# Kernel tuning notes

Hardware: AMD Instinct MI355X
Metric: run time of the kernel (lower is better)

The kernel has to match this reference:

```python
"""One inference step of a 2-layer interleaved hybrid decoder (RG-LRU / S5), prompt and sample groups.

Trunk: layer i uses token mixer (i mod 2): 0 -> RG-LRU recurrent block (Griffin/Hawk), 1 -> grouped MIMO
complex-diagonal S5 layer. Every layer: x += post_norm(mixer(pre_norm(x))); x += post_norm(swiglu(pre_norm(x))).
16 learned meta tokens are prepended to each prompt sequence and dropped from y_prompt.

Inputs:
  x_prompt       (BATCH, SEQ, D_MODEL)
  x_sample       (DEC_BATCH, DEC_SEQ, D_MODEL)
  state_lru_h    (N_LRU_LAYERS, DEC_BATCH, D_RNN)              RG-LRU hidden state
  state_lru_conv (N_LRU_LAYERS, DEC_BATCH, CONV_W-1, D_RNN)     last 3 conv-input rows
  state_s5_re    (N_S5_LAYERS, DEC_BATCH, S5_GROUPS, S5_STATE)  Re of S5 state
  state_s5_im    (N_S5_LAYERS, DEC_BATCH, S5_GROUPS, S5_STATE)  Im of S5 state
  followed by the weights.
Output tuple:
  (y_prompt (BATCH, SEQ, D_MODEL), y_sample (DEC_BATCH, DEC_SEQ, D_MODEL),
   new_lru_h_prompt (N_LRU_LAYERS, BATCH, D_RNN), new_lru_conv_prompt (N_LRU_LAYERS, BATCH, CONV_W-1, D_RNN),
   new_s5_re_prompt (N_S5_LAYERS, BATCH, S5_GROUPS, S5_STATE), new_s5_im_prompt (same),
   new_lru_h_sample (N_LRU_LAYERS, DEC_BATCH, D_RNN), new_lru_conv_sample (N_LRU_LAYERS, DEC_BATCH, CONV_W-1, D_RNN),
   new_s5_re_sample (N_S5_LAYERS, DEC_BATCH, S5_GROUPS, S5_STATE), new_s5_im_sample (same))
"""
import math
import jax, jax.numpy as jnp
from jax import lax

D_MODEL = 1024
BATCH = 8
SEQ = 2048
DEPTH = 2
DEC_BATCH = 128
DEC_SEQ = 1

N_MIXERS = 2
N_META = 16
RMS_EPS = 1e-6
D_RNN = -(-4 * D_MODEL // (3 * 128)) * 128
LRU_BLOCKS = 16
LRU_BW = D_RNN // LRU_BLOCKS
CONV_W = 4
LRU_C = 8.0
S5_GROUP = 16
S5_GROUPS = D_MODEL // S5_GROUP
S5_STATE = 64
CHUNK = 128
D_FF = -(-8 * D_MODEL // (3 * 256)) * 256
N_LRU_LAYERS = (DEPTH + N_MIXERS - 1) // N_MIXERS
N_S5_LAYERS = DEPTH // N_MIXERS


def rms_norm(x, g):
    xf = x.astype(jnp.float32)
    y = xf * lax.rsqrt(jnp.mean(xf * xf, axis=-1, keepdims=True) + RMS_EPS)
    return (y * g.astype(jnp.float32)).astype(x.dtype)


def swiglu(x, w_in, w_out):
    gate, up = jnp.split(x @ w_in, 2, axis=-1)
    return (jax.nn.silu(gate) * up) @ w_out


def causal_conv(x, buf, w, b):
    T = x.shape[1]
    xp = jnp.concatenate([buf.astype(x.dtype), x], axis=1)
    y = b + sum(w[k] * xp[:, k:k + T] for k in range(CONV_W))
    return y, xp[:, T:]


def lru_scan(a, b, h0):
    def step(h, ab):
        a_t, b_t = ab
        h = a_t * h + b_t
        return h, h
    h_last, hs = lax.scan(step, h0, (a.swapaxes(0, 1), b.swapaxes(0, 1)))
    return h_last, hs.swapaxes(0, 1)


def rglru_mixer(xn, h0, conv0, w_in, w_conv, b_conv, w_a, b_a, w_x, b_x, lam, w_out):
    B, T, _ = xn.shape
    xb, gb = jnp.split(xn @ w_in, 2, axis=-1)
    xc, conv_new = causal_conv(xb, conv0, w_conv, b_conv)
    xblk = xc.reshape(B, T, LRU_BLOCKS, LRU_BW)
    r = jax.nn.sigmoid(jnp.einsum('bthi,hij->bthj', xblk, w_a).reshape(B, T, D_RNN) + b_a)
    ig = jax.nn.sigmoid(jnp.einsum('bthi,hij->bthj', xblk, w_x).reshape(B, T, D_RNN) + b_x)
    log_a = -LRU_C * r.astype(jnp.float32) * jax.nn.softplus(-lam.astype(jnp.float32))
    a = jnp.exp(log_a)
    b = jnp.sqrt(-jnp.expm1(2.0 * log_a)) * (ig * xc).astype(jnp.float32)
    h_last, hs = lru_scan(a, b, h0.astype(jnp.float32))
    out = (hs.astype(xn.dtype) * jax.nn.gelu(gb)) @ w_out
    return out, h_last, conv_new


def _combine(e1, e2):
    a1, b1 = e1
    a2, b2 = e2
    return a1 * a2, a2 * b1 + b2


def s5_block(h0, u, abar, bbar, c):
    bu = jnp.einsum('btgc,gpc->btgp', u.astype(jnp.complex64), bbar)
    a = jnp.broadcast_to(abar, bu.shape)
    a_cum, h_loc = lax.associative_scan(_combine, (a, bu), axis=1)
    h = h_loc + a_cum * h0[:, None]
    y = jnp.real(jnp.einsum('gcp,btgp->btgc', c, h))
    return h[:, -1], y


def s5_mixer(xn, h0_re, h0_im, lead, lam_re, lam_im, log_dt, b_re, b_im, c_re, c_im, d_skip, w_out):
    B, T, D = xn.shape
    f32 = jnp.float32
    A = lax.complex(lam_re.astype(f32), lam_im.astype(f32))
    dt = jnp.exp(log_dt.astype(f32))[:, None]
    abar = jnp.exp(dt * A)
    bbar = ((abar - 1.0) / A)[:, :, None] * lax.complex(b_re.astype(f32), b_im.astype(f32))
    c = lax.complex(c_re.astype(f32), c_im.astype(f32))
    u = xn.astype(f32).reshape(B, T, S5_GROUPS, S5_GROUP)
    h0 = lax.complex(h0_re.astype(f32), h0_im.astype(f32))
    h, y_lead = s5_block(h0, u[:, :lead], abar, bbar, c)
    ys = [y_lead]
    n_rest = (T - lead) // CHUNK
    if n_rest > 0:
        u_rest = u[:, lead:].reshape(B, n_rest, CHUNK, S5_GROUPS, S5_GROUP).swapaxes(0, 1)
        h, y_rest = lax.scan(lambda hc, uc: s5_block(hc, uc, abar, bbar, c), h, u_rest)
        ys.append(y_rest.swapaxes(0, 1).reshape(B, T - lead, S5_GROUPS, S5_GROUP))
    y = jnp.concatenate(ys, axis=1).reshape(B, T, D) + d_skip.astype(f32) * xn.astype(f32)
    z = jax.nn.gelu(y).astype(xn.dtype)
    za, zb = jnp.split(z @ w_out, 2, axis=-1)
    return za * jax.nn.sigmoid(zb), jnp.real(h), jnp.imag(h)


def setup_inputs(seed: int = 0) -> dict:
    key = jax.random.key(seed)
    ks = jax.random.split(key, 32)
    nrm = jax.random.normal
    f32 = jnp.float32
    L1, L2 = N_LRU_LAYERS, N_S5_LAYERS
    a0 = jax.random.uniform(ks[14], (L1, D_RNN), f32, 0.9, 0.999)
    n_idx = jnp.arange(S5_STATE, dtype=f32)
    return {
        'x_prompt': nrm(ks[0], (BATCH, SEQ, D_MODEL), f32),
        'x_sample': nrm(ks[1], (DEC_BATCH, DEC_SEQ, D_MODEL), f32),
        'state_lru_h': 0.5 * nrm(ks[2], (L1, DEC_BATCH, D_RNN), f32),
        'state_lru_conv': nrm(ks[3], (L1, DEC_BATCH, CONV_W - 1, D_RNN), f32),
        'state_s5_re': 0.5 * nrm(ks[4], (L2, DEC_BATCH, S5_GROUPS, S5_STATE), f32),
        'state_s5_im': 0.5 * nrm(ks[5], (L2, DEC_BATCH, S5_GROUPS, S5_STATE), f32),
        'meta_tokens': nrm(ks[6], (N_META, D_MODEL), f32),
        'norm_gains': 1.0 + 0.1 * nrm(ks[7], (DEPTH, 4, D_MODEL), f32),
        'lru_w_in': nrm(ks[8], (L1, D_MODEL, 2 * D_RNN), f32) * D_MODEL ** -0.5,
        'lru_w_conv': nrm(ks[9], (L1, CONV_W, D_RNN), f32) * CONV_W ** -0.5,
        'lru_b_conv': 0.01 * nrm(ks[10], (L1, D_RNN), f32),
        'lru_w_a': nrm(ks[11], (L1, LRU_BLOCKS, LRU_BW, LRU_BW), f32) * LRU_BW ** -0.5,
        'lru_b_a': 0.1 * nrm(ks[12], (L1, D_RNN), f32),
        'lru_w_x': nrm(ks[13], (L1, LRU_BLOCKS, LRU_BW, LRU_BW), f32) * LRU_BW ** -0.5,
        'lru_b_x': 0.1 * nrm(ks[15], (L1, D_RNN), f32),
        'lru_lambda': jnp.log(a0) - jnp.log1p(-a0),
        'lru_w_out': nrm(ks[16], (L1, D_RNN, D_MODEL), f32) * D_RNN ** -0.5,
        's5_lambda_re': -0.5 + 0.01 * nrm(ks[17], (L2, S5_GROUPS, S5_STATE), f32),
        's5_lambda_im': math.pi * n_idx + 0.01 * nrm(ks[18], (L2, S5_GROUPS, S5_STATE), f32),
        's5_log_dt': jax.random.uniform(ks[19], (L2, S5_GROUPS), f32, math.log(0.001), math.log(0.1)),
        's5_b_re': nrm(ks[20], (L2, S5_GROUPS, S5_STATE, S5_GROUP), f32) * (2 * S5_GROUP) ** -0.5,
        's5_b_im': nrm(ks[21], (L2, S5_GROUPS, S5_STATE, S5_GROUP), f32) * (2 * S5_GROUP) ** -0.5,
        's5_c_re': nrm(ks[22], (L2, S5_GROUPS, S5_GROUP, S5_STATE), f32) * S5_STATE ** -0.5,
        's5_c_im': nrm(ks[23], (L2, S5_GROUPS, S5_GROUP, S5_STATE), f32) * S5_STATE ** -0.5,
        's5_d': nrm(ks[24], (L2, D_MODEL), f32),
        's5_w_out': nrm(ks[25], (L2, D_MODEL, 2 * D_MODEL), f32) * D_MODEL ** -0.5,
        'ffn_w_in': nrm(ks[26], (DEPTH, D_MODEL, 2 * D_FF), f32) * D_MODEL ** -0.5,
        'ffn_w_out': nrm(ks[27], (DEPTH, D_FF, D_MODEL), f32) * D_FF ** -0.5,
    }


def reference(x_prompt, x_sample, state_lru_h, state_lru_conv, state_s5_re, state_s5_im,
              meta_tokens, norm_gains, lru_w_in, lru_w_conv, lru_b_conv, lru_w_a, lru_b_a,
              lru_w_x, lru_b_x, lru_lambda, lru_w_out, s5_lambda_re, s5_lambda_im, s5_log_dt,
              s5_b_re, s5_b_im, s5_c_re, s5_c_im, s5_d, s5_w_out, ffn_w_in, ffn_w_out):
    Bp = x_prompt.shape[0]
    x_p = jnp.concatenate(
        [jnp.broadcast_to(meta_tokens.astype(x_prompt.dtype)[None], (Bp, N_META, D_MODEL)), x_prompt], axis=1)
    x_s = x_sample
    lru_h_p, lru_cv_p, s5_re_p, s5_im_p = [], [], [], []
    lru_h_s, lru_cv_s, s5_re_s, s5_im_s = [], [], [], []
    for i in range(DEPTH):
        g = norm_gains[i]
        j = i // N_MIXERS
        xn_p = rms_norm(x_p, g[0])
        xn_s = rms_norm(x_s, g[0])
        if i % N_MIXERS == 0:
            prm = (lru_w_in[j], lru_w_conv[j], lru_b_conv[j], lru_w_a[j], lru_b_a[j],
                   lru_w_x[j], lru_b_x[j], lru_lambda[j], lru_w_out[j])
            m_p, h_p, cv_p = rglru_mixer(xn_p, jnp.zeros((Bp, D_RNN), jnp.float32),
                                         jnp.zeros((Bp, CONV_W - 1, D_RNN), x_p.dtype), *prm)
            m_s, h_s, cv_s = rglru_mixer(xn_s, state_lru_h[j], state_lru_conv[j], *prm)
            lru_h_p.append(h_p); lru_cv_p.append(cv_p)
            lru_h_s.append(h_s); lru_cv_s.append(cv_s)
        else:
            prm = (s5_lambda_re[j], s5_lambda_im[j], s5_log_dt[j], s5_b_re[j], s5_b_im[j],
                   s5_c_re[j], s5_c_im[j], s5_d[j], s5_w_out[j])
            zeros_state = jnp.zeros((Bp, S5_GROUPS, S5_STATE), jnp.float32)
            m_p, re_p, im_p = s5_mixer(xn_p, zeros_state, zeros_state, N_META, *prm)
            m_s, re_s, im_s = s5_mixer(xn_s, state_s5_re[j], state_s5_im[j], x_s.shape[1], *prm)
            s5_re_p.append(re_p); s5_im_p.append(im_p)
            s5_re_s.append(re_s); s5_im_s.append(im_s)
        x_p = x_p + rms_norm(m_p, g[1])
        x_s = x_s + rms_norm(m_s, g[1])
        x_p = x_p + rms_norm(swiglu(rms_norm(x_p, g[2]), ffn_w_in[i], ffn_w_out[i]), g[3])
        x_s = x_s + rms_norm(swiglu(rms_norm(x_s, g[2]), ffn_w_in[i], ffn_w_out[i]), g[3])
    y_prompt = x_p[:, N_META:]
    y_sample = x_s
    new_lru_h_prompt = jnp.stack(lru_h_p)
    new_lru_conv_prompt = jnp.stack(lru_cv_p)
    new_s5_re_prompt = jnp.stack(s5_re_p)
    new_s5_im_prompt = jnp.stack(s5_im_p)
    new_lru_h_sample = jnp.stack(lru_h_s)
    new_lru_conv_sample = jnp.stack(lru_cv_s)
    new_s5_re_sample = jnp.stack(s5_re_s)
    new_s5_im_sample = jnp.stack(s5_im_s)
    return (y_prompt, y_sample, new_lru_h_prompt, new_lru_conv_prompt, new_s5_re_prompt, new_s5_im_prompt,
            new_lru_h_sample, new_lru_conv_sample, new_s5_re_sample, new_s5_im_sample)
```

## Files before the change

kernel.hip:

```cpp
#include <hip/hip_runtime.h>
#include <cstdio>
#include <cstdint>
namespace pg8 {
#define PG8_LAS __attribute__((address_space(3)))
typedef unsigned short bf16_t;
typedef short bf16x8 __attribute__((ext_vector_type(8)));
typedef float f32x4 __attribute__((ext_vector_type(4)));
typedef unsigned u32x4 __attribute__((ext_vector_type(4)));
constexpr int BM = 256, BK = 64, HALF = 128, HTB = HALF * BK * 2  , STAGE_BYTES = 8 * HTB, NXCD = 8, WGM = 8;

__host__ __device__ __forceinline__ int lds_byte(int r, int c) { const int st = (r >> 4) * 2 + (c >> 5), rr = r & 15, cc = c & 31, ob = rr * 64 + cc * 2; return st * 1024 + (ob ^ (((ob >> 9) & 1) << 5)); }
__host__ __device__ __forceinline__ void stage_rc(int b, int& R, int& C) { const int st = b / 1024, sb = b % 1024, swz = sb ^ (((sb >> 9) & 1) << 5); R = (st >> 1) * 16 + swz / 64; C = (st & 1) * 32 + (swz % 64) / 2; }
__host__ __device__ __forceinline__ int perm32(int rho) { const int n = rho >> 4, i = rho & 15; return 8 * (i >> 2) + 4 * n + (i & 3); }

struct Unit { int pm, pn, koff, ks; };
struct Gemm { const bf16_t* A; const bf16_t* Bt; int M, N, K, ld; };

struct StaticOrder {
    int nM, nN, nwg, G, c;
    __host__ __device__ void init(int M, int N, int G_, int c_) { nM = M / BM; nN = N / BM; nwg = nM * nN; G = G_; c = c_; }
    __host__ __device__ bool next(int i, Unit& u) const {
        const long L = (long)i * G + c; if (L >= nwg) return false;
        int wgid = (int)L; { const int q = nwg / NXCD, r = nwg % NXCD, xcd = wgid % NXCD, off = wgid / NXCD; wgid = (xcd < r ? xcd * (q + 1) : r * (q + 1) + (xcd - r) * q) + off; }
        const int nig = WGM * nN, gid = wgid / nig, fm = gid * WGM, gsz = (nM - fm) < WGM ? (nM - fm) : WGM;
// ... 29 lines not shown
            for (int n = 0; n < 2; ++n) bv[bj][n] = bias ? *(const f32x4*)(bias + bcol0 + bj * HALF + 4 * n) : (f32x4){0.f, 0.f, 0.f, 0.f};
#pragma unroll
        for (int ai = 0; ai < 2; ++ai)
#pragma unroll
            for (int m = 0; m < 4; ++m) { bf16_t* rowp = base + (size_t)(row0 + ai * HALF + m * 16) * ldc + col0;
#pragma unroll
                for (int bj = 0; bj < 2; ++bj) { f32x4 v0 = acc[ai][bj][m][0] + bv[bj][0], v1 = acc[ai][bj][m][1] + bv[bj][1];
                    if (ACT == 1) { f32x2 a = gelu_pk((f32x2){v0[0], v0[1]}), b = gelu_pk((f32x2){v0[2], v0[3]}), c = gelu_pk((f32x2){v1[0], v1[1]}), d = gelu_pk((f32x2){v1[2], v1[3]});
                        v0 = (f32x4){a.x, a.y, b.x, b.y}; v1 = (f32x4){c.x, c.y, d.x, d.y}; }
                    v0 = v0 * sc; v1 = v1 * sc; u32x4 w; w.x = cvt_pk_bf16(v0[0], v0[1]); w.y = cvt_pk_bf16(v0[2], v0[3]); w.z = cvt_pk_bf16(v1[0], v1[1]); w.w = cvt_pk_bf16(v1[2], v1[3]);
                    *(u32x4*)(rowp + bj * HALF) = w; } }
    }
};

__device__ __forceinline__ float gelu_tanh_f(float x) {
    const float u = x * (1.0f + 0.044715f * x * x);
    const float e = __builtin_amdgcn_exp2f(-2.302208198f * u);
    return x * __builtin_amdgcn_rcpf(1.0f + e);
}
__device__ __forceinline__ float sigmoid_f(float x) { return __builtin_amdgcn_rcpf(1.0f + __builtin_amdgcn_exp2f(-1.442695041f * x)); }

struct EpiXG {
    static constexpr bool PERM = true, AFTER_DRAIN = false;
    bf16_t* O;
    __device__ __forceinline__ void operator()(const f32x4 (&acc)[2][2][4][2], const Unit& u, int wr, int wc, int fr, int fq) const {
        const int row0 = u.pm * BM + wr * 64 + fr, col0 = u.pn * BM + wc * 32 + 8 * fq;
#pragma unroll
        for (int ai = 0; ai < 2; ++ai)
#pragma unroll
            for (int m = 0; m < 4; ++m) { bf16_t* rowp = O + (size_t)(row0 + ai * HALF + m * 16) * 2816 + col0;
#pragma unroll
                for (int bj = 0; bj < 2; ++bj) { f32x4 v0 = acc[ai][bj][m][0], v1 = acc[ai][bj][m][1];
                    if (u.pn * BM + bj * HALF >= 1408) {
#pragma unroll
                        for (int j = 0; j < 4; ++j) { v0[j] = gelu_tanh_f(v0[j]); v1[j] = gelu_tanh_f(v1[j]); } }
                    u32x4 w; w.x = cvt_pk_bf16(v0[0], v0[1]); w.y = cvt_pk_bf16(v0[2], v0[3]); w.z = cvt_pk_bf16(v1[0], v1[1]); w.w = cvt_pk_bf16(v1[2], v1[3]);
                    *(u32x4*)(rowp + bj * HALF) = w; } }
    }
};
template <int ACT> struct EpiGated {
    static constexpr bool PERM = true, AFTER_DRAIN = false;
    bf16_t* O; int ldc;
    __device__ __forceinline__ void operator()(const f32x4 (&acc)[2][2][4][2], const Unit& u, int wr, int wc, int fr, int fq) const {
        const int row0 = u.pm * BM + wr * 64 + fr, col0 = u.pn * HALF + wc * 32 + 8 * fq;
#pragma unroll
        for (int ai = 0; ai < 2; ++ai)
#pragma unroll
            for (int m = 0; m < 4; ++m) { bf16_t* rowp = O + (size_t)(row0 + ai * HALF + m * 16) * ldc + col0;
                f32x4 o[2];
#pragma unroll
                for (int n = 0; n < 2; ++n)
#pragma unroll
                    for (int j = 0; j < 4; ++j) { const float a = acc[ai][0][m][n][j], b = acc[ai][1][m][n][j];
                        o[n][j] = (ACT == 0) ? (a * sigmoid_f(a)) * b : a * sigmoid_f(b); }
                u32x4 w; w.x = cvt_pk_bf16(o[0][0], o[0][1]); w.y = cvt_pk_bf16(o[0][2], o[0][3]); w.z = cvt_pk_bf16(o[1][0], o[1][1]); w.w = cvt_pk_bf16(o[1][2], o[1][3]);
                *(u32x4*)rowp = w; }
    }
};
struct EpiPlain {
    static constexpr bool PERM = true, AFTER_DRAIN = false;
    bf16_t* O; int ldc;
    __device__ __forceinline__ void operator()(const f32x4 (&acc)[2][2][4][2], const Unit& u, int wr, int wc, int fr, int fq) const {
        const int row0 = u.pm * BM + wr * 64 + fr, col0 = u.pn * BM + wc * 32 + 8 * fq;
#pragma unroll
        for (int ai = 0; ai < 2; ++ai)
#pragma unroll
            for (int m = 0; m < 4; ++m) { bf16_t* rowp = O + (size_t)(row0 + ai * HALF + m * 16) * ldc + col0;
#pragma unroll
                for (int bj = 0; bj < 2; ++bj) { const f32x4 v0 = acc[ai][bj][m][0], v1 = acc[ai][bj][m][1];
                    u32x4 w; w.x = cvt_pk_bf16(v0[0], v0[1]); w.y = cvt_pk_bf16(v0[2], v0[3]); w.z = cvt_pk_bf16(v1[0], v1[1]); w.w = cvt_pk_bf16(v1[2], v1[3]);
                    *(u32x4*)(rowp + bj * HALF) = w; } }
    }
};


struct SplitOrder {
// ... 259 lines not shown
            else XB_SPIN(xb_ld(&bar[XB_TOPGEN]) == tg, bar);
            __builtin_amdgcn_fence(__ATOMIC_ACQUIRE, "agent");
            xb_add(&bar[XB_XGEN(b.x)], 1u);
            asm volatile("s_waitcnt vmcnt(0)" ::: "memory");
        } else {
            XB_SPIN(xb_ld(&bar[XB_XGEN(b.x)]) == gen, bar);
            __builtin_amdgcn_fence(__ATOMIC_ACQUIRE, "agent");
            asm volatile("s_waitcnt vmcnt(0)" ::: "memory");
        }
    }
    __syncthreads();
}

struct Args { const float* in[28]; float* out; unsigned char* ws; int ph_lo, ph_hi; };
enum { I_XP = 0, I_XS, I_LH, I_LC, I_SRE, I_SIM, I_META, I_GAIN, I_LWIN, I_LWCONV, I_LBCONV, I_LWA, I_LBA, I_LWX, I_LBX, I_LLAM, I_LWOUT,
       I_SLRE, I_SLIM, I_SLDT, I_SBRE, I_SBIM, I_SCRE, I_SCIM, I_SD, I_SWOUT, I_FWIN, I_FWOUT };

struct Ctx {
    LAS unsigned char* lds;
    int tid, lane, wave, vcu, G;
    const float* const* in; float* out; unsigned char* ws;
};

__device__ __forceinline__ void transpose_item(const float* W, int K, int N, bf16* WT, int half, LAS float* scr, int item, int lane) {
    const int nblk = N / 32, kb = item / nblk, nb = item % nblk, k0 = 64 * kb, n0 = 32 * nb;
    int r0 = n0;
    if (half) { const int c = n0 < half ? n0 : n0 - half; r0 = 256 * (c >> 7) + (c & 127) + (n0 < half ? 0 : 128); }
#pragma unroll 8
    for (int i = 0; i < 32; ++i) { const int kk = 2 * i + (lane >> 5); scr[kk * 33 + (lane & 31)] = W[(size_t)(k0 + kk) * N + n0 + (lane & 31)]; }
    LDS_WAIT(); asm volatile("" ::: "memory");
    const int c = lane & 7;
#pragma unroll
    for (int j = 0; j < 4; ++j) { const int n = (lane >> 3) + 8 * j; const LAS float* s = scr + (8 * c) * 33 + n;
        v4u o; o.x = pk2(s[0 * 33], s[1 * 33]); o.y = pk2(s[2 * 33], s[3 * 33]); o.z = pk2(s[4 * 33], s[5 * 33]); o.w = pk2(s[6 * 33], s[7 * 33]);
        *(GAS v4u*)(WT + (size_t)(r0 + n) * K + k0 + 8 * c) = o; }
    LDS_WAIT(); asm volatile("" ::: "memory");
}
__device__ __forceinline__ const float* x0_row(const Ctx& C, int r) {
    if (r < R_META) return C.in[I_XP] + (size_t)r * D;
    if (r < R_SMP) return C.in[I_META] + (size_t)(r - R_META) * D;
    return C.in[I_XS] + (size_t)(r - R_SMP) * D;
}
__device__ __forceinline__ float* xs_row(const Ctx& C, int r) {
    if (r < R_META) return C.out + O_YP + (size_t)r * D;
    return (float*)(C.ws + WS_XEX) + (size_t)(r - R_META) * D;
}
__device__ __forceinline__ float sin2pi(float turns) { return __builtin_amdgcn_sinf(turns - rintf(turns)); }
__device__ __forceinline__ float cos2pi(float turns) { return __builtin_amdgcn_cosf(turns - rintf(turns)); }

__device__ __forceinline__ void s5_prep_group(const Ctx& C, int g) {
    LAS float* PWr = (LAS float*)(C.lds + RING_OFF);
    LAS float* PWi = PWr + 17 * 64;
// ... 40 lines not shown
            v[q] = val; }
        v4u o; o.x = pk2(v[0], v[1]); o.y = pk2(v[2], v[3]); o.z = pk2(v[4], v[5]); o.w = pk2(v[6], v[7]);
        *(GAS v4u*)(WY + (size_t)n * 384 + kg * 8) = o; }
    bf16* WE = (bf16*)(C.ws + WS_S5WE) + (size_t)g * 128 * 256;
    for (int e = tid; e < 128 * 32; e += 512) { const int n = e >> 5, kg = e & 31, p = n & 63, im = n >> 6; float v[8];
#pragma unroll
        for (int q = 0; q < 8; ++q) { const int k = kg * 8 + q, s = k >> 4, ci = k & 15;
            const float pr = PWr[(15 - s) * 64 + p], pi = PWi[(15 - s) * 64 + p], br = BBr[p * 16 + ci], bi = BBi[p * 16 + ci];
            v[q] = im ? (pr * bi + pi * br) : (pr * br - pi * bi); }
        v4u o; o.x = pk2(v[0], v[1]); o.y = pk2(v[2], v[3]); o.z = pk2(v[4], v[5]); o.w = pk2(v[6], v[7]);
        *(GAS v4u*)(WE + (size_t)n * 256 + kg * 8) = o; }
    __syncthreads();
}

__device__ __forceinline__ void p0_prologue(const Ctx& C) {
    __syncthreads();
    if (C.vcu < 64) s5_prep_group(C, C.vcu);
    LAS float* scr = (LAS float*)(C.lds + RING_OFF + C.wave * 16384);
    const int gw = C.vcu * NWAVES + C.wave, NGW = C.G * NWAVES;
    constexpr int I_1 = (1024 / 64) * (2816 / 32), I_2 = (1408 / 64) * (1024 / 32), I_3 = (1024 / 64) * (5632 / 32), I_4 = (2816 / 64) * (1024 / 32), I_5 = (1024 / 64) * (2048 / 32);
    constexpr int NITEMS = I_1 + I_2 + 2 * I_3 + 2 * I_4 + I_5;
    for (int it = gw; it < NITEMS; it += NGW) {
        int r = it;
        if (r < I_1) { transpose_item(C.in[I_LWIN], 1024, 2816, (bf16*)(C.ws + WS_W1T), 0, scr, r, C.lane); continue; } r -= I_1;
        if (r < I_2) { transpose_item(C.in[I_LWOUT], 1408, 1024, (bf16*)(C.ws + WS_W2T), 0, scr, r, C.lane); continue; } r -= I_2;
        if (r < I_3) { transpose_item(C.in[I_FWIN], 1024, 5632, (bf16*)(C.ws + WS_W3T), 2816, scr, r, C.lane); continue; } r -= I_3;
        if (r < I_3) { transpose_item(C.in[I_FWIN] + (size_t)1024 * 5632, 1024, 5632, (bf16*)(C.ws + WS_W3T) + (size_t)5632 * 1024, 2816, scr, r, C.lane); continue; } r -= I_3;
        if (r < I_4) { transpose_item(C.in[I_FWOUT], 2816, 1024, (bf16*)(C.ws + WS_W4T), 0, scr, r, C.lane); continue; } r -= I_4;
        if (r < I_4) { transpose_item(C.in[I_FWOUT] + (size_t)2816 * 1024, 2816, 1024, (bf16*)(C.ws + WS_W4T) + (size_t)1024 * 2816, 0, scr, r, C.lane); continue; } r -= I_4;
        transpose_item(C.in[I_SWOUT], 1024, 2048, (bf16*)(C.ws + WS_W5T), 1024, scr, r, C.lane);
    }
    { bf16* WG = (bf16*)(C.ws + WS_WGT); const int gt = (C.vcu * NWAVES + C.wave) * 64 + C.lane, NT = C.G * 512;
      for (int e = gt; e < 16 * 2 * 96 * 96; e += NT) { const int i = e % 96, j = (e / 96) % 96, gate = (e / 9216) & 1, h = e / 18432;
          const float* wsel = gate ? C.in[I_LWX] : C.in[I_LWA]; float v = 0.f; if (i < 88 && j < 88) v = wsel[(size_t)(h * 88 + i) * 88 + j];
          WG[e] = (bf16)f2bf(v); } }
    { const float* gain = C.in[I_GAIN]; bf16* XN = (bf16*)(C.ws + WS_XN);
      for (int r = gw; r < R_END; r += NGW) {
          const GAS f32x4* xr = (const GAS f32x4*)x0_row(C, r) + C.lane; f32x4 v[4]; float s = 0.f;
#pragma unroll
          for (int j = 0; j < 4; ++j) { v[j] = xr[64 * j]; s += (v[j].x * v[j].x + v[j].y * v[j].y) + (v[j].z * v[j].z + v[j].w * v[j].w); }
          const float rs = rsqrtf(wave_sum(s) * (1.f / D) + RMS_EPS);
          GAS v2u* o8 = (GAS v2u*)(XN + (size_t)r * D) + C.lane;
#pragma unroll
          for (int j = 0; j < 4; ++j) { const f32x4 gg = *((const GAS f32x4*)gain + C.lane + 64 * j);
              v2u o; o.x = pk2(v[j].x * rs * gg.x, v[j].y * rs * gg.y); o.y = pk2(v[j].z * rs * gg.z, v[j].w * rs * gg.w); o8[64 * j] = o; } } }
}

template <int MODE>
__device__ __forceinline__ void nr_phase(const Ctx& C, const bf16* MB, const float* ga, const float* gb, int nslab, int ldn, bool glu) {
    const float* slab = (const float*)(C.ws + WS_SLAB);
    const int gw = C.vcu * NWAVES + C.wave, NGW = C.G * NWAVES, lane = C.lane;
    bf16* XN = (bf16*)(C.ws + WS_XN); bf16* XNS = (bf16*)(C.ws + WS_R1);
    for (int r = gw; r < R_END; r += NGW) {
        if (MODE == 3 && r >= R_META && r < R_SMP) continue;
        const float* xsrc = (MODE == 0) ? x0_row(C, r) : xs_row(C, r);
        float* xdst = (MODE == 3 && r >= R_SMP) ? C.out + O_YS + (size_t)(r - R_SMP) * D : xs_row(C, r);
        const GAS v2u* mr = (const GAS v2u*)(MB + (size_t)r * D) + lane;
        f32x4 m[4], x[4]; float s = 0.f;
#pragma unroll
        for (int j = 0; j < 4; ++j) {
            if (r < R_META) { const v2u w = mr[64 * j]; m[j] = (f32x4){bflo(w.x), bfhi(w.x), bflo(w.y), bfhi(w.y)}; }
            else {
                const int er = r - R_META; f32x4 a0 = {0.f, 0.f, 0.f, 0.f}, a1 = {0.f, 0.f, 0.f, 0.f};
                const int cz = glu ? 256 * (2 * j + (lane >> 5)) + 4 * (lane & 31) : 256 * j + 4 * lane;
                for (int sidx = 0; sidx < nslab; ++sidx) { const float* sp = slab + ((size_t)sidx * 144 + er) * ldn + cz;
                    a0 = a0 + *(const GAS f32x4*)sp; if (glu) a1 = a1 + *(const GAS f32x4*)(sp + 128); }
                if (glu) { a0.x *= sigmoid_f(a1.x); a0.y *= sigmoid_f(a1.y); a0.z *= sigmoid_f(a1.z); a0.w *= sigmoid_f(a1.w); }
                m[j] = a0; }
            x[j] = *((const GAS f32x4*)xsrc + lane + 64 * j);
            s += (m[j].x * m[j].x + m[j].y * m[j].y) + (m[j].z * m[j].z + m[j].w * m[j].w); }
        const float rs = rsqrtf(wave_sum(s) * (1.f / D) + RMS_EPS);
        float s2 = 0.f;
#pragma unroll
        for (int j = 0; j < 4; ++j) { const f32x4 gg = *((const GAS f32x4*)ga + lane + 64 * j);
            x[j] = x[j] + m[j] * rs * gg; s2 += (x[j].x * x[j].x + x[j].y * x[j].y) + (x[j].z * x[j].z + x[j].w * x[j].w);
            *((GAS f32x4*)xdst + lane + 64 * j) = x[j]; }
        if (MODE == 3) continue;
        const float rs2 = rsqrtf(wave_sum(s2) * (1.f / D) + RMS_EPS);
        v2u o[4];
#pragma unroll
        for (int j = 0; j < 4; ++j) { const f32x4 gg = *((const GAS f32x4*)gb + lane + 64 * j);
            o[j].x = pk2(x[j].x * rs2 * gg.x, x[j].y * rs2 * gg.y); o[j].y = pk2(x[j].z * rs2 * gg.z, x[j].w * rs2 * gg.w); }
        if (MODE == 1) {
            if (r < R_META) { const int b = r >> 11, jt = r & 2047, rb = b * 129 + 1 + (jt >> 4), s = jt & 15;
#pragma unroll
                for (int j = 0; j < 4; ++j) *(GAS v2u*)(XNS + (((size_t)rb * 64 + 16 * j + (lane >> 2)) * 16 + s) * 16 + 4 * (lane & 3)) = o[j]; }
            else if (r < R_SMP) { const int s = r - R_META;
                for (int b = 0; b < NBATCH; ++b)
#pragma unroll
                    for (int j = 0; j < 4; ++j) *(GAS v2u*)(XNS + (((size_t)(b * 129) * 64 + 16 * j + (lane >> 2)) * 16 + s) * 16 + 4 * (lane & 3)) = o[j]; }
            else { const int rb = 1032 + (r - R_SMP);
#pragma unroll
                for (int j = 0; j < 4; ++j) *(GAS v2u*)(XNS + (((size_t)rb * 64 + 16 * j + (lane >> 2)) * 16 + 0) * 16 + 4 * (lane & 3)) = o[j];
                GAS v2u* zb = (GAS v2u*)(XNS + (size_t)rb * 64 * 256);
                for (int e = lane; e < 64 * 60; e += 64) { const int g = e / 60, q = e % 60; zb[g * 64 + 4 + q] = (v2u){0u, 0u}; } }
        } else {
            GAS v2u* o8 = (GAS v2u*)(XN + (size_t)r * D) + lane;
#pragma unroll
            for (int j = 0; j < 4; ++j) o8[64 * j] = o[j];
        }
    }
}

constexpr int L2_XB = 0, L2_XCA = 23552, L2_XCF = 50176, L2_AGG = 101376, L2_CW = 107520;
typedef float f32x2 __attribute__((ext_vector_type(2)));

__device__ __forceinline__ void lru2_block(const Ctx& C) {
    const int b = C.vcu >> 5, h = (C.vcu >> 1) & 15, half = C.vcu & 1;
    const int tid = C.tid, lane = C.lane, w = C.wave, fr = lane & 15, fq = lane >> 4, ch0 = 88 * h;
    LAS bf16* XB = (LAS bf16*)(C.lds + RING_OFF + L2_XB); LAS bf16* XCA = (LAS bf16*)(C.lds + RING_OFF + L2_XCA); LAS float* XCF = (LAS float*)(C.lds + RING_OFF + L2_XCF);
    LAS f32x2* AGG = (LAS f32x2*)(C.lds + RING_OFF + L2_AGG); LAS float* CW = (LAS float*)(C.lds + RING_OFF + L2_CW);
    const bf16* XG = (const bf16*)(C.ws + WS_R1); bf16* A2 = (bf16*)(C.ws + WS_R2);
    float ba[3], bx[3], c1[3]; int chg[3], cll[3]; bool valid[3]; bf16x8 bA[3][3], bX[3][3];
    { const bf16* WG = (const bf16*)(C.ws + WS_WGT);
#pragma unroll
      for (int nt = 0; nt < 3; ++nt) { const int cl = 48 * half + 16 * nt + fr; valid[nt] = cl < 88; cll[nt] = cl < 88 ? cl : 87; chg[nt] = ch0 + cll[nt];
          ba[nt] = C.in[I_LBA][chg[nt]]; bx[nt] = C.in[I_LBX][chg[nt]]; c1[nt] = -8.0f * 1.442695041f * log1pf(expf(-C.in[I_LLAM][chg[nt]]));
#pragma unroll
          for (int ks = 0; ks < 3; ++ks) { bA[nt][ks] = *(const GAS bf16x8*)(WG + ((size_t)(h * 2 + 0) * 96 + cl) * 96 + ks * 32 + fq * 8);
              bX[nt][ks] = *(const GAS bf16x8*)(WG + ((size_t)(h * 2 + 1) * 96 + cl) * 96 + ks * 32 + fq * 8); } } }
    __syncthreads();
    for (int e = tid; e < 5 * 96; e += 512) { const int k = e / 96, i = e % 96; float v = 0.f;
// ... 240 lines not shown
#endif
#define NREP(k) (((DUP_MASK >> (k)) & 1) ? 2 : 1)
__global__ void __launch_bounds__(NWAVES * 64, 2) hybrid_fwd(Args args) {
    extern __shared__ __attribute__((aligned(16))) unsigned char lds_raw[];
    Ctx C;
    C.lds = (LAS unsigned char*)lds_raw;
    C.tid = threadIdx.x; C.lane = C.tid & 63; C.wave = __builtin_amdgcn_readfirstlane(C.tid >> 6);
    C.G = gridDim.x; { const int bx = blockIdx.x; C.vcu = (C.G % 8 == 0) ? (bx % 8) * (C.G / 8) + bx / 8 : bx; }
    C.in = args.in; C.out = args.out; C.ws = args.ws;
    volatile LAS unsigned* MISC = (volatile LAS unsigned*)(C.lds + MISC_OFF);
    for (int u = C.tid; u < (LDS_BYTES - LDSCTL_OFF) / 4; u += NWAVES * 64) ((LAS unsigned*)(C.lds + LDSCTL_OFF))[u] = 0u;
    __syncthreads();
    const int lo = args.ph_lo, hi = args.ph_hi;
    XcdBarrier bar; bar.bar = (unsigned*)(C.ws + WS_CTL) + CW_BAR; bar.x = 0; bar.st = nullptr;
    if (hi - lo > 1) bar = xcd_barrier_post((unsigned*)(C.ws + WS_CTL) + CW_BAR, MISC + 8);
#define IN(k) (lo <= (k) && (k) < hi)
#define SEAM(k) do { if (IN(k) && IN((k) + 1)) xcd_barrier(bar); } while (0)
    const float* gain = args.in[I_GAIN];
    bf16* XN = (bf16*)(C.ws + WS_XN); bf16* R1 = (bf16*)(C.ws + WS_R1); bf16* R2 = (bf16*)(C.ws + WS_R2);

    if (IN(0)) { p0_prologue(C); } SEAM(0);
    if (IN(1)) {
        pg8::Gemm g{XN, (const bf16*)(C.ws + WS_W1T), MROWS, 2816, 1024, 1024}; pg8::StaticOrder S; S.init(MROWS, 2816, C.G, (int)blockIdx.x);
        pg8::EpiXG E{R1};
        pg8::gemm_phase<pg8::EpiXG, pg8::StaticOrder, PG8_ALIGN, PG8_SP2>(C.lds + RING_OFF, g, S, E);
    } SEAM(1);
    if (IN(2)) {
        lru2_block(C);
    } SEAM(2);
    if (IN(3)) {
        pg8::Gemm g{R2, (const bf16*)(C.ws + WS_W2T), 16384, 1024, 1408, 1408}; pg8::StaticOrder S; S.init(16384, 1024, C.G, (int)blockIdx.x);
        pg8::EpiPlain E{R1, 1024};
        pg8::gemm_phase<pg8::EpiPlain, pg8::StaticOrder, PG8_ALIGN, PG8_SP2>(C.lds + RING_OFF, g, S, E);
        pg8::Gemm g2{R2, (const bf16*)(C.ws + WS_W2T), MROWS, 1024, 128, 1408}; pg8::SplitOrder S2{4, 11, 128, C.G, (int)blockIdx.x, 64};
        pg8::EpiSlab E2{(float*)(C.ws + WS_SLAB), 1024};
        pg8::gemm_phase<pg8::EpiSlab, pg8::SplitOrder, PG8_ALIGN, PG8_SP2>(C.lds + RING_OFF, g2, S2, E2);
    } SEAM(3);
    if (IN(4)) { nr_phase<0>(C, R1, gain + 1 * D, gain + 2 * D, 11, 1024, false); } SEAM(4);
    if (IN(5)) {
        pg8::Gemm g{XN, (const bf16*)(C.ws + WS_W3T), MROWS, 5632, 1024, 1024}; pg8::StaticOrder S; S.init(MROWS, 5632, C.G, (int)blockIdx.x);
        pg8::EpiGated<0> E{R1, 2816};
        pg8::gemm_phase<pg8::EpiGated<0>, pg8::StaticOrder, PG8_ALIGN, PG8_SP2>(C.lds + RING_OFF, g, S, E);
    } SEAM(5);
    if (IN(6)) {
        pg8::Gemm g{R1, (const bf16*)(C.ws + WS_W4T), 16384, 1024, 2816, 2816}; pg8::StaticOrder S; S.init(16384, 1024, C.G, (int)blockIdx.x);
        pg8::EpiPlain E{R2, 1024};
        pg8::gemm_phase<pg8::EpiPlain, pg8::StaticOrder, PG8_ALIGN, PG8_SP2>(C.lds + RING_OFF, g, S, E);
        pg8::Gemm g2{R1, (const bf16*)(C.ws + WS_W4T), MROWS, 1024, 256, 2816}; pg8::SplitOrder S2{4, 11, 256, C.G, (int)blockIdx.x, 64};
        pg8::EpiSlab E2{(float*)(C.ws + WS_SLAB), 1024};
        pg8::gemm_phase<pg8::EpiSlab, pg8::SplitOrder, PG8_ALIGN, PG8_SP2>(C.lds + RING_OFF, g2, S2, E2);
    } SEAM(6);
    if (IN(7)) { nr_phase<1>(C, R2, gain + 3 * D, gain + 4 * D, 11, 1024, false); } SEAM(7);
    if (IN(8)) {
        for (int it = C.vcu; it < 576; it += C.G) s5_item(C, it);
    } SEAM(8);
    if (IN(9)) {
        pg8::Gemm g{R2, (const bf16*)(C.ws + WS_W5T), 16384, 2048, 1024, 1024}; pg8::StaticOrder S; S.init(16384, 2048, C.G, (int)blockIdx.x);
        pg8::EpiGated<1> E{R1, 1024};
        pg8::gemm_phase<pg8::EpiGated<1>, pg8::StaticOrder, PG8_ALIGN, PG8_SP2>(C.lds + RING_OFF, g, S, E);
        pg8::Gemm g2{R2, (const bf16*)(C.ws + WS_W5T), MROWS, 2048, 256, 1024}; pg8::SplitOrder S2{8, 4, 256, C.G, (int)blockIdx.x, 64};
        pg8::EpiSlab E2{(float*)(C.ws + WS_SLAB), 2048};
        pg8::gemm_phase<pg8::EpiSlab, pg8::SplitOrder, PG8_ALIGN, PG8_SP2>(C.lds + RING_OFF, g2, S2, E2);
    } SEAM(9);
    if (IN(10)) { nr_phase<2>(C, R1, gain + 5 * D, gain + 6 * D, 4, 2048, true); } SEAM(10);
    if (IN(11)) {
        pg8::Gemm g{XN, (const bf16*)(C.ws + WS_W3T) + (size_t)5632 * 1024, MROWS, 5632, 1024, 1024}; pg8::StaticOrder S; S.init(MROWS, 5632, C.G, (int)blockIdx.x);
        pg8::EpiGated<0> E{R1, 2816};
        pg8::gemm_phase<pg8::EpiGated<0>, pg8::StaticOrder, PG8_ALIGN, PG8_SP2>(C.lds + RING_OFF, g, S, E);
    } SEAM(11);
    if (IN(12)) {
        pg8::Gemm g{R1, (const bf16*)(C.ws + WS_W4T) + (size_t)1024 * 2816, 16384, 1024, 2816, 2816}; pg8::StaticOrder S; S.init(16384, 1024, C.G, (int)blockIdx.x);
        pg8::EpiPlain E{R2, 1024};
        pg8::gemm_phase<pg8::EpiPlain, pg8::StaticOrder, PG8_ALIGN, PG8_SP2>(C.lds + RING_OFF, g, S, E);
        pg8::Gemm g2{R1, (const bf16*)(C.ws + WS_W4T) + (size_t)1024 * 2816, MROWS, 1024, 256, 2816}; pg8::SplitOrder S2{4, 11, 256, C.G, (int)blockIdx.x, 64};
        pg8::EpiSlab E2{(float*)(C.ws + WS_SLAB), 1024};
        pg8::gemm_phase<pg8::EpiSlab, pg8::SplitOrder, PG8_ALIGN, PG8_SP2>(C.lds + RING_OFF, g2, S2, E2);
    } SEAM(12);
    if (IN(13)) { nr_phase<3>(C, R2, gain + 7 * D, gain, 11, 1024, false); }
#undef IN
#undef SEAM
}

#ifndef MK_ONE_LAUNCH
#define MK_ONE_LAUNCH 1
#endif
extern "C" void kernel_launch(void* const* d_in, const int* in_sizes, int n_in, void* d_out, int out_size, void* d_ws, size_t ws_size, hipStream_t stream) {
    static int grid = 0;
    if (grid == 0) {
        if (n_in != 28 || out_size != (int)O_END || ws_size < WS_END) { fprintf(stderr, "kernel_launch: unexpected shapes: n_in %d out %d ws %zu (need %zu)\n", n_in, out_size, ws_size, (size_t)WS_END); grid = -1; return; }
        int dev = 0, cus = 0, per_cu = 0;
        if (hipGetDevice(&dev) != hipSuccess || hipDeviceGetAttribute(&cus, hipDeviceAttributeMultiprocessorCount, dev) != hipSuccess) { grid = -1; return; }
        if (hipFuncSetAttribute((const void*)hybrid_fwd, hipFuncAttributeMaxDynamicSharedMemorySize, LDS_BYTES) != hipSuccess) { fprintf(stderr, "kernel_launch: hipFuncSetAttribute failed\n"); grid = -1; return; }
        if (hipOccupancyMaxActiveBlocksPerMultiprocessor(&per_cu, (const void*)hybrid_fwd, NWAVES * 64, LDS_BYTES) != hipSuccess || per_cu < 1) { fprintf(stderr, "kernel_launch: occupancy query says %d\n", per_cu); }
        (void)hipGetLastError();
        grid = cus;
        if (grid != 256) fprintf(stderr, "kernel_launch: %d CUs (built for 256)\n", grid);
    }
    if (grid < 0) return;
    (void)in_sizes;
    if (hipMemsetAsync((char*)d_ws + WS_CTL, 0, CTL_ZERO_BYTES, stream) != hipSuccess) return;
    Args a{};
// ... 11 lines not shown
```

Measured before the change: 1.209 ms.

## Fold RMSNorm gains into weights and apply row rstd in GEMM epilogues

The pre-norm gain vectors are now multiplied into the transposed weight matrices during the prologue. The per-row inverse RMS is stored separately and applied in the GEMM epilogues (EpiXG, EpiGated), so the activation buffer holds the raw bf16 residual instead of a normalized copy. The residual stream is now kept in bf16 in the XN buffer instead of fp32, and the final output rows are written straight from the last norm phase. The intent is to cut per-row gain loads and multiplies and shrink residual traffic, at the cost of bf16 precision on the residual and an extra rstd load per epilogue row.

```diff
diff --git a/kernel.hip b/kernel.hip
--- a/kernel.hip
+++ b/kernel.hip
@@ -75,15 +75,15 @@
 
 struct EpiXG {
     static constexpr bool PERM = true, AFTER_DRAIN = false;
-    bf16_t* O;
+    bf16_t* O; const float* rstd;
     __device__ __forceinline__ void operator()(const f32x4 (&acc)[2][2][4][2], const Unit& u, int wr, int wc, int fr, int fq) const {
         const int row0 = u.pm * BM + wr * 64 + fr, col0 = u.pn * BM + wc * 32 + 8 * fq;
 #pragma unroll
         for (int ai = 0; ai < 2; ++ai)
 #pragma unroll
-            for (int m = 0; m < 4; ++m) { bf16_t* rowp = O + (size_t)(row0 + ai * HALF + m * 16) * 2816 + col0;
-#pragma unroll
-                for (int bj = 0; bj < 2; ++bj) { f32x4 v0 = acc[ai][bj][m][0], v1 = acc[ai][bj][m][1];
+            for (int m = 0; m < 4; ++m) { bf16_t* rowp = O + (size_t)(row0 + ai * HALF + m * 16) * 2816 + col0; const float rs = rstd[row0 + ai * HALF + m * 16];
+#pragma unroll
+                for (int bj = 0; bj < 2; ++bj) { f32x4 v0 = acc[ai][bj][m][0] * rs, v1 = acc[ai][bj][m][1] * rs;
                     if (u.pn * BM + bj * HALF >= 1408) {
 #pragma unroll
                         for (int j = 0; j < 4; ++j) { v0[j] = gelu_tanh_f(v0[j]); v1[j] = gelu_tanh_f(v1[j]); } }
@@ -93,18 +93,19 @@
 };
 template <int ACT> struct EpiGated {
     static constexpr bool PERM = true, AFTER_DRAIN = false;
-    bf16_t* O; int ldc;
+    bf16_t* O; int ldc; const float* rstd;
     __device__ __forceinline__ void operator()(const f32x4 (&acc)[2][2][4][2], const Unit& u, int wr, int wc, int fr, int fq) const {
         const int row0 = u.pm * BM + wr * 64 + fr, col0 = u.pn * HALF + wc * 32 + 8 * fq;
 #pragma unroll
         for (int ai = 0; ai < 2; ++ai)
 #pragma unroll
             for (int m = 0; m < 4; ++m) { bf16_t* rowp = O + (size_t)(row0 + ai * HALF + m * 16) * ldc + col0;
+                const float rs = rstd ? rstd[row0 + ai * HALF + m * 16] : 1.0f;
                 f32x4 o[2];
 #pragma unroll
                 for (int n = 0; n < 2; ++n)
 #pragma unroll
-                    for (int j = 0; j < 4; ++j) { const float a = acc[ai][0][m][n][j], b = acc[ai][1][m][n][j];
+                    for (int j = 0; j < 4; ++j) { const float a = acc[ai][0][m][n][j] * rs, b = acc[ai][1][m][n][j] * rs;
                         o[n][j] = (ACT == 0) ? (a * sigmoid_f(a)) * b : a * sigmoid_f(b); }
                 u32x4 w; w.x = cvt_pk_bf16(o[0][0], o[0][1]); w.y = cvt_pk_bf16(o[0][2], o[0][3]); w.z = cvt_pk_bf16(o[1][0], o[1][1]); w.w = cvt_pk_bf16(o[1][2], o[1][3]);
                 *(u32x4*)rowp = w; }
@@ -410,12 +411,16 @@
     const float* const* in; float* out; unsigned char* ws;
 };
 
-__device__ __forceinline__ void transpose_item(const float* W, int K, int N, bf16* WT, int half, LAS float* scr, int item, int lane) {
+__device__ __forceinline__ void transpose_item(const float* W, int K, int N, bf16* WT, int half, const float* gain, LAS float* scr, int item, int lane) {
     const int nblk = N / 32, kb = item / nblk, nb = item % nblk, k0 = 64 * kb, n0 = 32 * nb;
     int r0 = n0;
     if (half) { const int c = n0 < half ? n0 : n0 - half; r0 = 256 * (c >> 7) + (c & 127) + (n0 < half ? 0 : 128); }
-#pragma unroll 8
-    for (int i = 0; i < 32; ++i) { const int kk = 2 * i + (lane >> 5); scr[kk * 33 + (lane & 31)] = W[(size_t)(k0 + kk) * N + n0 + (lane & 31)]; }
+    f32x4 v[8];
+#pragma unroll
+    for (int i = 0; i < 8; ++i) { const int kk = 8 * i + (lane >> 3); v[i] = *(const GAS f32x4*)(W + (size_t)(k0 + kk) * N + n0 + 4 * (lane & 7)); }
+#pragma unroll
+    for (int i = 0; i < 8; ++i) { const int kk = 8 * i + (lane >> 3); const float gk = gain ? gain[k0 + kk] : 1.0f; LAS float* d = scr + kk * 33 + 4 * (lane & 7);
+        d[0] = v[i].x * gk; d[1] = v[i].y * gk; d[2] = v[i].z * gk; d[3] = v[i].w * gk; }
     LDS_WAIT(); asm volatile("" ::: "memory");
     const int c = lane & 7;
 #pragma unroll
@@ -502,40 +507,40 @@
     constexpr int NITEMS = I_1 + I_2 + 2 * I_3 + 2 * I_4 + I_5;
     for (int it = gw; it < NITEMS; it += NGW) {
         int r = it;
-        if (r < I_1) { transpose_item(C.in[I_LWIN], 1024, 2816, (bf16*)(C.ws + WS_W1T), 0, scr, r, C.lane); continue; } r -= I_1;
-        if (r < I_2) { transpose_item(C.in[I_LWOUT], 1408, 1024, (bf16*)(C.ws + WS_W2T), 0, scr, r, C.lane); continue; } r -= I_2;
-        if (r < I_3) { transpose_item(C.in[I_FWIN], 1024, 5632, (bf16*)(C.ws + WS_W3T), 2816, scr, r, C.lane); continue; } r -= I_3;
-        if (r < I_3) { transpose_item(C.in[I_FWIN] + (size_t)1024 * 5632, 1024, 5632, (bf16*)(C.ws + WS_W3T) + (size_t)5632 * 1024, 2816, scr, r, C.lane); continue; } r -= I_3;
-        if (r < I_4) { transpose_item(C.in[I_FWOUT], 2816, 1024, (bf16*)(C.ws + WS_W4T), 0, scr, r, C.lane); continue; } r -= I_4;
-        if (r < I_4) { transpose_item(C.in[I_FWOUT] + (size_t)2816 * 1024, 2816, 1024, (bf16*)(C.ws + WS_W4T) + (size_t)1024 * 2816, 0, scr, r, C.lane); continue; } r -= I_4;
-        transpose_item(C.in[I_SWOUT], 1024, 2048, (bf16*)(C.ws + WS_W5T), 1024, scr, r, C.lane);
+        if (r < I_1) { transpose_item(C.in[I_LWIN], 1024, 2816, (bf16*)(C.ws + WS_W1T), 0, C.in[I_GAIN] + 0 * D, scr, r, C.lane); continue; } r -= I_1;
+        if (r < I_2) { transpose_item(C.in[I_LWOUT], 1408, 1024, (bf16*)(C.ws + WS_W2T), 0, nullptr, scr, r, C.lane); continue; } r -= I_2;
+        if (r < I_3) { transpose_item(C.in[I_FWIN], 1024, 5632, (bf16*)(C.ws + WS_W3T), 2816, C.in[I_GAIN] + 2 * D, scr, r, C.lane); continue; } r -= I_3;
+        if (r < I_3) { transpose_item(C.in[I_FWIN] + (size_t)1024 * 5632, 1024, 5632, (bf16*)(C.ws + WS_W3T) + (size_t)5632 * 1024, 2816, C.in[I_GAIN] + 6 * D, scr, r, C.lane); continue; } r -= I_3;
+        if (r < I_4) { transpose_item(C.in[I_FWOUT], 2816, 1024, (bf16*)(C.ws + WS_W4T), 0, nullptr, scr, r, C.lane); continue; } r -= I_4;
+        if (r < I_4) { transpose_item(C.in[I_FWOUT] + (size_t)2816 * 1024, 2816, 1024, (bf16*)(C.ws + WS_W4T) + (size_t)1024 * 2816, 0, nullptr, scr, r, C.lane); continue; } r -= I_4;
+        transpose_item(C.in[I_SWOUT], 1024, 2048, (bf16*)(C.ws + WS_W5T), 1024, nullptr, scr, r, C.lane);
     }
     { bf16* WG = (bf16*)(C.ws + WS_WGT); const int gt = (C.vcu * NWAVES + C.wave) * 64 + C.lane, NT = C.G * 512;
       for (int e = gt; e < 16 * 2 * 96 * 96; e += NT) { const int i = e % 96, j = (e / 96) % 96, gate = (e / 9216) & 1, h = e / 18432;
           const float* wsel = gate ? C.in[I_LWX] : C.in[I_LWA]; float v = 0.f; if (i < 88 && j < 88) v = wsel[(size_t)(h * 88 + i) * 88 + j];
           WG[e] = (bf16)f2bf(v); } }
-    { const float* gain = C.in[I_GAIN]; bf16* XN = (bf16*)(C.ws + WS_XN);
+    { bf16* X = (bf16*)(C.ws + WS_XN); float* RSTD = (float*)(C.ws + WS_XEX);
       for (int r = gw; r < R_END; r += NGW) {
           const GAS f32x4* xr = (const GAS f32x4*)x0_row(C, r) + C.lane; f32x4 v[4]; float s = 0.f;
 #pragma unroll
           for (int j = 0; j < 4; ++j) { v[j] = xr[64 * j]; s += (v[j].x * v[j].x + v[j].y * v[j].y) + (v[j].z * v[j].z + v[j].w * v[j].w); }
           const float rs = rsqrtf(wave_sum(s) * (1.f / D) + RMS_EPS);
-          GAS v2u* o8 = (GAS v2u*)(XN + (size_t)r * D) + C.lane;
-#pragma unroll
-          for (int j = 0; j < 4; ++j) { const f32x4 gg = *((const GAS f32x4*)gain + C.lane + 64 * j);
-              v2u o; o.x = pk2(v[j].x * rs * gg.x, v[j].y * rs * gg.y); o.y = pk2(v[j].z * rs * gg.z, v[j].w * rs * gg.w); o8[64 * j] = o; } } }
+          if (C.lane == 0) RSTD[r] = rs;
+          GAS v2u* o8 = (GAS v2u*)(X + (size_t)r * D) + C.lane;
+#pragma unroll
+          for (int j = 0; j < 4; ++j) { v2u o; o.x = pk2(v[j].x, v[j].y); o.y = pk2(v[j].z, v[j].w); o8[64 * j] = o; } }
+      if (gw == 0) for (int r = R_END + C.lane; r < MROWS; r += 64) RSTD[r] = 0.f; }
 }
 
 template <int MODE>
-__device__ __forceinline__ void nr_phase(const Ctx& C, const bf16* MB, const float* ga, const float* gb, int nslab, int ldn, bool glu) {
+__device__ __forceinline__ void nr_phase(const Ctx& C, const bf16* MB, const float* ga, const float* gb, int nslab, int ldn, bool glu, int r_lo) {
     const float* slab = (const float*)(C.ws + WS_SLAB);
     const int gw = C.vcu * NWAVES + C.wave, NGW = C.G * NWAVES, lane = C.lane;
-    bf16* XN = (bf16*)(C.ws + WS_XN); bf16* XNS = (bf16*)(C.ws + WS_R1);
-    for (int r = gw; r < R_END; r += NGW) {
+    bf16* X = (bf16*)(C.ws + WS_XN); bf16* XNS = (bf16*)(C.ws + WS_R1); float* RSTD = (float*)(C.ws + WS_XEX);
+    for (int r = r_lo + gw; r < R_END; r += NGW) {
         if (MODE == 3 && r >= R_META && r < R_SMP) continue;
-        const float* xsrc = (MODE == 0) ? x0_row(C, r) : xs_row(C, r);
-        float* xdst = (MODE == 3 && r >= R_SMP) ? C.out + O_YS + (size_t)(r - R_SMP) * D : xs_row(C, r);
         const GAS v2u* mr = (const GAS v2u*)(MB + (size_t)r * D) + lane;
+        GAS v2u* xr = (GAS v2u*)(X + (size_t)r * D) + lane;
         f32x4 m[4], x[4]; float s = 0.f;
 #pragma unroll
         for (int j = 0; j < 4; ++j) {
@@ -547,21 +552,27 @@
                     a0 = a0 + *(const GAS f32x4*)sp; if (glu) a1 = a1 + *(const GAS f32x4*)(sp + 128); }
                 if (glu) { a0.x *= sigmoid_f(a1.x); a0.y *= sigmoid_f(a1.y); a0.z *= sigmoid_f(a1.z); a0.w *= sigmoid_f(a1.w); }
                 m[j] = a0; }
-            x[j] = *((const GAS f32x4*)xsrc + lane + 64 * j);
+            const v2u xw = xr[64 * j]; x[j] = (f32x4){bflo(xw.x), bfhi(xw.x), bflo(xw.y), bfhi(xw.y)};
             s += (m[j].x * m[j].x + m[j].y * m[j].y) + (m[j].z * m[j].z + m[j].w * m[j].w); }
         const float rs = rsqrtf(wave_sum(s) * (1.f / D) + RMS_EPS);
         float s2 = 0.f;
 #pragma unroll
         for (int j = 0; j < 4; ++j) { const f32x4 gg = *((const GAS f32x4*)ga + lane + 64 * j);
-            x[j] = x[j] + m[j] * rs * gg; s2 += (x[j].x * x[j].x + x[j].y * x[j].y) + (x[j].z * x[j].z + x[j].w * x[j].w);
-            *((GAS f32x4*)xdst + lane + 64 * j) = x[j]; }
-        if (MODE == 3) continue;
+            x[j] = x[j] + m[j] * rs * gg; s2 += (x[j].x * x[j].x + x[j].y * x[j].y) + (x[j].z * x[j].z + x[j].w * x[j].w); }
+        if (MODE == 3) {
+            float* yd = (r < R_META) ? C.out + O_YP + (size_t)r * D : C.out + O_YS + (size_t)(r - R_SMP) * D;
+#pragma unroll
+            for (int j = 0; j < 4; ++j) *((GAS f32x4*)yd + lane + 64 * j) = x[j];
+            continue; }
+#pragma unroll
+        for (int j = 0; j < 4; ++j) { v2u o; o.x = pk2(x[j].x, x[j].y); o.y = pk2(x[j].z, x[j].w); xr[64 * j] = o; }
         const float rs2 = rsqrtf(wave_sum(s2) * (1.f / D) + RMS_EPS);
-        v2u o[4];
-#pragma unroll
-        for (int j = 0; j < 4; ++j) { const f32x4 gg = *((const GAS f32x4*)gb + lane + 64 * j);
-            o[j].x = pk2(x[j].x * rs2 * gg.x, x[j].y * rs2 * gg.y); o[j].y = pk2(x[j].z * rs2 * gg.z, x[j].w * rs2 * gg.w); }
+        if (lane == 0) RSTD[r] = rs2;
         if (MODE == 1) {
+            v2u o[4];
+#pragma unroll
+            for (int j = 0; j < 4; ++j) { const f32x4 gg = *((const GAS f32x4*)gb + lane + 64 * j);
+                o[j].x = pk2(x[j].x * rs2 * gg.x, x[j].y * rs2 * gg.y); o[j].y = pk2(x[j].z * rs2 * gg.z, x[j].w * rs2 * gg.w); }
             if (r < R_META) { const int b = r >> 11, jt = r & 2047, rb = b * 129 + 1 + (jt >> 4), s = jt & 15;
 #pragma unroll
                 for (int j = 0; j < 4; ++j) *(GAS v2u*)(XNS + (((size_t)rb * 64 + 16 * j + (lane >> 2)) * 16 + s) * 16 + 4 * (lane & 3)) = o[j]; }
@@ -574,10 +585,6 @@
                 for (int j = 0; j < 4; ++j) *(GAS v2u*)(XNS + (((size_t)rb * 64 + 16 * j + (lane >> 2)) * 16 + 0) * 16 + 4 * (lane & 3)) = o[j];
                 GAS v2u* zb = (GAS v2u*)(XNS + (size_t)rb * 64 * 256);
                 for (int e = lane; e < 64 * 60; e += 64) { const int g = e / 60, q = e % 60; zb[g * 64 + 4 + q] = (v2u){0u, 0u}; } }
-        } else {
-            GAS v2u* o8 = (GAS v2u*)(XN + (size_t)r * D) + lane;
-#pragma unroll
-            for (int j = 0; j < 4; ++j) o8[64 * j] = o[j];
         }
     }
 }
@@ -864,7 +871,7 @@
     if (IN(0)) { p0_prologue(C); } SEAM(0);
     if (IN(1)) {
         pg8::Gemm g{XN, (const bf16*)(C.ws + WS_W1T), MROWS, 2816, 1024, 1024}; pg8::StaticOrder S; S.init(MROWS, 2816, C.G, (int)blockIdx.x);
-        pg8::EpiXG E{R1};
+        pg8::EpiXG E{R1, (const float*)(C.ws + WS_XEX)};
         pg8::gemm_phase<pg8::EpiXG, pg8::StaticOrder, PG8_ALIGN, PG8_SP2>(C.lds + RING_OFF, g, S, E);
     } SEAM(1);
     if (IN(2)) {
@@ -878,10 +885,10 @@
         pg8::EpiSlab E2{(float*)(C.ws + WS_SLAB), 1024};
         pg8::gemm_phase<pg8::EpiSlab, pg8::SplitOrder, PG8_ALIGN, PG8_SP2>(C.lds + RING_OFF, g2, S2, E2);
     } SEAM(3);
-    if (IN(4)) { nr_phase<0>(C, R1, gain + 1 * D, gain + 2 * D, 11, 1024, false); } SEAM(4);
+    if (IN(4)) { nr_phase<0>(C, R1, gain + 1 * D, gain + 2 * D, 11, 1024, false, 0); } SEAM(4);
     if (IN(5)) {
         pg8::Gemm g{XN, (const bf16*)(C.ws + WS_W3T), MROWS, 5632, 1024, 1024}; pg8::StaticOrder S; S.init(MROWS, 5632, C.G, (int)blockIdx.x);
-        pg8::EpiGated<0> E{R1, 2816};
+        pg8::EpiGated<0> E{R1, 2816, (const float*)(C.ws + WS_XEX)};
         pg8::gemm_phase<pg8::EpiGated<0>, pg8::StaticOrder, PG8_ALIGN, PG8_SP2>(C.lds + RING_OFF, g, S, E);
     } SEAM(5);
     if (IN(6)) {
@@ -892,22 +899,22 @@
         pg8::EpiSlab E2{(float*)(C.ws + WS_SLAB), 1024};
         pg8::gemm_phase<pg8::EpiSlab, pg8::SplitOrder, PG8_ALIGN, PG8_SP2>(C.lds + RING_OFF, g2, S2, E2);
     } SEAM(6);
-    if (IN(7)) { nr_phase<1>(C, R2, gain + 3 * D, gain + 4 * D, 11, 1024, false); } SEAM(7);
+    if (IN(7)) { nr_phase<1>(C, R2, gain + 3 * D, gain + 4 * D, 11, 1024, false, 0); } SEAM(7);
     if (IN(8)) {
         for (int it = C.vcu; it < 576; it += C.G) s5_item(C, it);
     } SEAM(8);
     if (IN(9)) {
         pg8::Gemm g{R2, (const bf16*)(C.ws + WS_W5T), 16384, 2048, 1024, 1024}; pg8::StaticOrder S; S.init(16384, 2048, C.G, (int)blockIdx.x);
-        pg8::EpiGated<1> E{R1, 1024};
+        pg8::EpiGated<1> E{R1, 1024, nullptr};
         pg8::gemm_phase<pg8::EpiGated<1>, pg8::StaticOrder, PG8_ALIGN, PG8_SP2>(C.lds + RING_OFF, g, S, E);
         pg8::Gemm g2{R2, (const bf16*)(C.ws + WS_W5T), MROWS, 2048, 256, 1024}; pg8::SplitOrder S2{8, 4, 256, C.G, (int)blockIdx.x, 64};
         pg8::EpiSlab E2{(float*)(C.ws + WS_SLAB), 2048};
         pg8::gemm_phase<pg8::EpiSlab, pg8::SplitOrder, PG8_ALIGN, PG8_SP2>(C.lds + RING_OFF, g2, S2, E2);
     } SEAM(9);
-    if (IN(10)) { nr_phase<2>(C, R1, gain + 5 * D, gain + 6 * D, 4, 2048, true); } SEAM(10);
+    if (IN(10)) { nr_phase<2>(C, R1, gain + 5 * D, gain + 6 * D, 4, 2048, true, 0); } SEAM(10);
     if (IN(11)) {
         pg8::Gemm g{XN, (const bf16*)(C.ws + WS_W3T) + (size_t)5632 * 1024, MROWS, 5632, 1024, 1024}; pg8::StaticOrder S; S.init(MROWS, 5632, C.G, (int)blockIdx.x);
-        pg8::EpiGated<0> E{R1, 2816};
+        pg8::EpiGated<0> E{R1, 2816, (const float*)(C.ws + WS_XEX)};
         pg8::gemm_phase<pg8::EpiGated<0>, pg8::StaticOrder, PG8_ALIGN, PG8_SP2>(C.lds + RING_OFF, g, S, E);
     } SEAM(11);
     if (IN(12)) {
@@ -918,7 +925,7 @@
         pg8::EpiSlab E2{(float*)(C.ws + WS_SLAB), 1024};
         pg8::gemm_phase<pg8::EpiSlab, pg8::SplitOrder, PG8_ALIGN, PG8_SP2>(C.lds + RING_OFF, g2, S2, E2);
     } SEAM(12);
-    if (IN(13)) { nr_phase<3>(C, R2, gain + 7 * D, gain, 11, 1024, false); }
+    if (IN(13)) { nr_phase<3>(C, R2, gain + 7 * D, gain, 11, 1024, false, 0); }
 #undef IN
 #undef SEAM
 }
```

New measurement: 1.139 ms. 1.06x faster.
